# Kernel optimization log

Hardware: AMD Instinct MI355X
Metric: run time of the kernel (lower is better)

Reference implementation:

```python
import math
import jax, jax.numpy as jnp
from jax import lax
import numpy as np

D_MODEL = 1024
BATCH = 2
SEQ = 8192
DEPTH = 2

NORM_EPS = 1e-6
MASK_VALUE = -1e30
D_FF = 2816
N_BRANCHES = 4
BRANCH_WIDTH = 512

HG_HEADS = 4
HG_KDIM = 128
HG_VDIM = BRANCH_WIDTH // HG_HEADS
HG_CHUNK = 64

S5_GROUP = 16
S5_GROUPS = BRANCH_WIDTH // S5_GROUP
S5_STATE = 64
S5_DT_MIN = 1e-3
S5_DT_MAX = 1e-1

CONV_CH = BRANCH_WIDTH
CONV_WIDTH = 31

ATT_HEAD_DIM = 128
ATT_CONFIGS = ((128, 1), (512, 4), (2048, 16))
ATT_GROUPS = len(ATT_CONFIGS)
ATT_HEADS_PER_GROUP = BRANCH_WIDTH // ATT_HEAD_DIM
ATT_HEADS = ATT_GROUPS * ATT_HEADS_PER_GROUP
ATT_QBLOCK = 128
ROPE_THETA = 500000.0
ROPE_DIM = ATT_HEAD_DIM // 4

IN_SPLITS = (HG_HEADS * HG_KDIM, HG_HEADS * HG_KDIM, HG_HEADS * HG_VDIM, HG_HEADS * HG_VDIM,
             BRANCH_WIDTH, 2 * CONV_CH, 3 * ATT_HEADS * ATT_HEAD_DIM, N_BRANCHES * D_MODEL)
IN_WIDTH = int(sum(IN_SPLITS))
IN_SPLIT_POINTS = tuple(int(v) for v in np.cumsum(IN_SPLITS)[:-1])


def _rmsnorm(x, gain):
    xf = x.astype(jnp.float32)
    y = xf * lax.rsqrt(jnp.mean(xf * xf, axis=-1, keepdims=True) + NORM_EPS)
    return (y * gain.astype(jnp.float32)).astype(x.dtype)


def _layernorm(x, gain, bias):
    xf = x.astype(jnp.float32)
    xc = xf - jnp.mean(xf, axis=-1, keepdims=True)
    var = jnp.mean(xc * xc, axis=-1, keepdims=True)
    y = xc * lax.rsqrt(var + NORM_EPS) * gain.astype(jnp.float32) + bias.astype(jnp.float32)
    return y.astype(x.dtype)


def _swiglu(x, w_gate, w_up, w_down):
    return (jax.nn.silu(x @ w_gate) * (x @ w_up)) @ w_down


def _hgrn2(q, f, i, g, lb, gnorm):
    f32 = jnp.float32
    Bsz, L, _ = q.shape
    n_chunks = L // HG_CHUNK
    f = f.astype(f32)
    lb = lb.astype(f32)
    qf = jax.nn.silu(q.astype(f32)) * (HG_KDIM ** -0.5)
    kf = (1.0 - lb) * jax.nn.sigmoid(-f)
    logf = jnp.log(lb + (1.0 - lb) * jax.nn.sigmoid(f))

    def heads(t, d):
        return t.reshape(Bsz, n_chunks, HG_CHUNK, HG_HEADS, d).transpose(1, 0, 3, 2, 4)

    qs, ks, gs = heads(qf, HG_KDIM), heads(kf, HG_KDIM), heads(logf, HG_KDIM)
    vs = heads(i.astype(f32), HG_VDIM)
    causal = jnp.tril(jnp.ones((HG_CHUNK, HG_CHUNK), dtype=bool))[:, :, None]

    def chunk_step(state, inp):
        qc, kc, vc, gc = inp
        b = jnp.cumsum(gc, axis=2)
        o_inter = jnp.einsum('bhck,bhkv->bhcv', qc * jnp.exp(b), state)
        rel = b[:, :, :, None, :] - b[:, :, None, :, :]
        decay = jnp.where(causal, jnp.exp(jnp.minimum(rel, 0.0)), 0.0)
        att = jnp.einsum('bhtk,bhsk,bhtsk->bhts', qc, kc, decay)
        o_intra = jnp.einsum('bhts,bhsv->bhtv', att, vc)
        b_last = b[:, :, -1:, :]
        new_state = jnp.exp(b_last[:, :, 0, :])[..., None] * state + jnp.einsum(
            'bhsk,bhsv->bhkv', kc * jnp.exp(b_last - b), vc)
        return new_state, o_inter + o_intra

    s0 = jnp.zeros((Bsz, HG_HEADS, HG_KDIM, HG_VDIM), f32)
    _, o = lax.scan(chunk_step, s0, (qs, ks, vs, gs))
    o = o.transpose(1, 0, 3, 2, 4).reshape(Bsz, L, HG_HEADS, HG_VDIM)
    o = o * lax.rsqrt(jnp.mean(o * o, axis=-1, keepdims=True) + NORM_EPS)
    o = o * gnorm.astype(f32).reshape(HG_HEADS, HG_VDIM)
    o = o.reshape(Bsz, L, HG_HEADS * HG_VDIM) * jax.nn.silu(g.astype(f32))
    return o.astype(q.dtype)


def _s5(u, a_re, a_im, log_dt, b_re, b_im, c_re, c_im, d_skip, w_glu):
    f32 = jnp.float32
    Bsz, L, _ = u.shape
    uf = u.astype(f32)
    a_re = a_re.astype(f32)
    a_im = a_im.astype(f32)
    b_re, b_im, c_re, c_im = (t.astype(f32) for t in (b_re, b_im, c_re, c_im))
    dt = jnp.exp(log_dt.astype(f32))[:, None]
    mag = jnp.exp(a_re * dt)
    ab_re = mag * jnp.cos(a_im * dt)
    ab_im = mag * jnp.sin(a_im * dt)
    den = a_re * a_re + a_im * a_im
    zr = ((ab_re - 1.0) * a_re + ab_im * a_im) / den
    zi = (ab_im * a_re - (ab_re - 1.0) * a_im) / den
    bb_re = zr[..., None] * b_re - zi[..., None] * b_im
    bb_im = zr[..., None] * b_im + zi[..., None] * b_re
    ug = uf.reshape(Bsz, L, S5_GROUPS, S5_GROUP)
    bu_re = jnp.einsum('blgc,gpc->blgp', ug, bb_re)
    bu_im = jnp.einsum('blgc,gpc->blgp', ug, bb_im)
    abar_re = jnp.broadcast_to(ab_re, bu_re.shape)
    abar_im = jnp.broadcast_to(ab_im, bu_im.shape)

    def combine(e1, e2):
        a1r, a1i, b1r, b1i = e1
        a2r, a2i, b2r, b2i = e2
        return (a2r * a1r - a2i * a1i, a2r * a1i + a2i * a1r,
                a2r * b1r - a2i * b1i + b2r, a2r * b1i + a2i * b1r + b2i)

    _, _, xr, xi = lax.associative_scan(combine, (abar_re, abar_im, bu_re, bu_im), axis=1)
    y = jnp.einsum('blgp,gcp->blgc', xr, c_re) - jnp.einsum('blgp,gcp->blgc', xi, c_im)
    y = y.reshape(Bsz, L, BRANCH_WIDTH) + d_skip.astype(f32) * uf
    z = jax.nn.gelu(y)
    za, zg = jnp.split(z @ w_glu.astype(f32), 2, axis=-1)
    return (za * jax.nn.sigmoid(zg)).astype(u.dtype)


def _conformer_conv(u, conv_w, conv_b, ln_g, ln_b):
    a, b = jnp.split(u, 2, axis=-1)
    z = a * jax.nn.sigmoid(b)
    z = lax.conv_general_dilated(
        z, conv_w[:, None, :].astype(z.dtype), window_strides=(1,),
        padding=((CONV_WIDTH - 1, 0),), dimension_numbers=('NWC', 'WIO', 'NWC'),
        feature_group_count=CONV_CH) + conv_b
    z = _layernorm(z, ln_g, ln_b)
    return jax.nn.silu(z)


def _partial_rope(x, positions):
    half = ROPE_DIM // 2
    inv_freq = ROPE_THETA ** (-jnp.arange(half, dtype=jnp.float32) / half)
    ang = positions.astype(jnp.float32)[..., None] * inv_freq
    cos = jnp.cos(ang)[:, :, None, :]
    sin = jnp.sin(ang)[:, :, None, :]
    xr = x[..., :ROPE_DIM].astype(jnp.float32)
    x1, x2 = xr[..., :half], xr[..., half:]
    rot = jnp.concatenate([x1 * cos - x2 * sin, x2 * cos + x1 * sin], axis=-1)
    return jnp.concatenate([rot.astype(x.dtype), x[..., ROPE_DIM:]], axis=-1)


def _strided_window_attention(q, k, v, window, dilation):
    f32 = jnp.float32
    Bsz, L, H, Dh = q.shape
    span = window // dilation
    n_sub = L // dilation
    nb = -(-n_sub // ATT_QBLOCK)
    pad = nb * ATT_QBLOCK - n_sub

    def gather(t):
        t = t.reshape(Bsz, n_sub, dilation, H, Dh).transpose(0, 2, 3, 1, 4)
        t = jnp.pad(t, ((0, 0), (0, 0), (0, 0), (0, pad), (0, 0)))
        return t.reshape(Bsz, dilation, H, nb, ATT_QBLOCK, Dh)

    def with_prev(t):
        prev = jnp.pad(t, ((0, 0), (0, 0), (0, 0), (1, 0), (0, 0), (0, 0)))[:, :, :, :-1]
        return jnp.concatenate([prev, t], axis=4)

    qb = gather(q)
    kk = with_prev(gather(k))
    vv = with_prev(gather(v))
    s = jnp.einsum('brhnqe,brhnke->brhnqk', qb, kk,
                   preferred_element_type=f32) * (Dh ** -0.5)
    qi = jnp.arange(ATT_QBLOCK)[:, None]
    kj = jnp.arange(2 * ATT_QBLOCK)[None, :]
    rel = ATT_QBLOCK + qi - kj
    band = (rel >= 0) & (rel <= span)
    not_first = jnp.arange(nb)[:, None, None] > 0
    valid = band[None] & (not_first | (kj[None] >= ATT_QBLOCK))
    s = jnp.where(valid, s, MASK_VALUE)
    lse = jax.nn.logsumexp(s, axis=-1)
    p = jnp.where(valid, jnp.exp(s - lse[..., None]), 0.0)
    o = jnp.einsum('brhnqk,brhnke->brhnqe', p, vv.astype(f32))
    o = o.reshape(Bsz, dilation, H, nb * ATT_QBLOCK, Dh)[:, :, :, :n_sub]
    o = o.transpose(0, 3, 1, 2, 4).reshape(Bsz, L, H, Dh)
    lse = lse.reshape(Bsz, dilation, H, nb * ATT_QBLOCK)[:, :, :, :n_sub]
    lse = lse.transpose(0, 3, 1, 2).reshape(Bsz, L, H)
    return o, lse


def _dilated_attention(qkv, positions):
    Bsz, L, _ = qkv.shape
    qkv = qkv.reshape(Bsz, L, 3, ATT_HEADS, ATT_HEAD_DIM)
    q = _partial_rope(qkv[:, :, 0], positions)
    k = _partial_rope(qkv[:, :, 1], positions)
    v = qkv[:, :, 2]
    outs, lses = [], []
    for gi, (window, dilation) in enumerate(ATT_CONFIGS):
        sl = slice(gi * ATT_HEADS_PER_GROUP, (gi + 1) * ATT_HEADS_PER_GROUP)
        o, lse = _strided_window_attention(q[:, :, sl], k[:, :, sl], v[:, :, sl], window, dilation)
        outs.append(o)
        lses.append(lse)
    w = jax.nn.softmax(jnp.stack(lses, axis=0), axis=0)
    out = jnp.sum(w[..., None] * jnp.stack(outs, axis=0), axis=0)
    return out.reshape(Bsz, L, ATT_HEADS_PER_GROUP * ATT_HEAD_DIM).astype(qkv.dtype)


def setup_inputs(seed: int = 0) -> dict:
    key = jax.random.key(seed)
    ks = iter(jax.random.split(key, 48))
    f32 = jnp.float32

    def nrm(shape, scale):
        return scale * jax.random.normal(next(ks), shape, f32)

    def gain(shape):
        return 1.0 + nrm(shape, 0.01)

    x = jax.random.normal(next(ks), (BATCH, SEQ, D_MODEL), f32)
    offsets = jax.random.randint(next(ks), (BATCH, 1), 0, 4096)
    positions = (offsets + jnp.arange(SEQ)[None, :]).astype(jnp.int32)
    a_im_base = jnp.pi * jnp.arange(S5_STATE, dtype=f32)
    return {
        'x': x,
        'positions': positions,
        'ffn1_norm': gain((DEPTH, D_MODEL)),
        'ffn1_w_gate': nrm((DEPTH, D_MODEL, D_FF), D_MODEL ** -0.5),
        'ffn1_w_up': nrm((DEPTH, D_MODEL, D_FF), D_MODEL ** -0.5),
        'ffn1_w_down': nrm((DEPTH, D_FF, D_MODEL), D_FF ** -0.5),
        'mix_norm': gain((DEPTH, D_MODEL)),
        'w_in': nrm((DEPTH, D_MODEL, IN_WIDTH), D_MODEL ** -0.5),
        'hg_lb_logits': nrm((DEPTH, HG_HEADS * HG_KDIM), 0.1),
        'hg_gnorm': gain((DEPTH, HG_HEADS * HG_VDIM)),
        's5_a_re': -0.5 + nrm((DEPTH, S5_GROUPS, S5_STATE), 0.01),
        's5_a_im': a_im_base + nrm((DEPTH, S5_GROUPS, S5_STATE), 0.01),
        's5_log_dt': jax.random.uniform(next(ks), (DEPTH, S5_GROUPS), f32,
                                        math.log(S5_DT_MIN), math.log(S5_DT_MAX)),
        's5_b_re': nrm((DEPTH, S5_GROUPS, S5_STATE, S5_GROUP), (2 * S5_GROUP) ** -0.5),
        's5_b_im': nrm((DEPTH, S5_GROUPS, S5_STATE, S5_GROUP), (2 * S5_GROUP) ** -0.5),
        's5_c_re': nrm((DEPTH, S5_GROUPS, S5_GROUP, S5_STATE), (2 * S5_STATE) ** -0.5),
        's5_c_im': nrm((DEPTH, S5_GROUPS, S5_GROUP, S5_STATE), (2 * S5_STATE) ** -0.5),
        's5_d': nrm((DEPTH, BRANCH_WIDTH), 1.0),
        's5_w_glu': nrm((DEPTH, BRANCH_WIDTH, 2 * BRANCH_WIDTH), BRANCH_WIDTH ** -0.5),
# ... rest of the reference not shown
```

## Files before the change

kernel.hip:

```cpp
#include <hip/hip_runtime.h>
#include <hip/hip_cooperative_groups.h>
#include <cstdio>
#include <cstdint>
namespace cg = cooperative_groups;

#define LAS __attribute__((address_space(3)))
typedef unsigned short bf16_t;
typedef short bf16x8 __attribute__((ext_vector_type(8)));
typedef float f32x4 __attribute__((ext_vector_type(4)));
typedef float f32x2 __attribute__((ext_vector_type(2)));
typedef unsigned u32x4 __attribute__((ext_vector_type(4)));
typedef unsigned u32x2 __attribute__((ext_vector_type(2)));

constexpr int BATCH = 2, SEQ = 8192, TOK = BATCH * SEQ, DM = 1024, DFF = 2816, NLAYER = 2, INW = 12288;
constexpr float NORM_EPS = 1e-6f;

__device__ __forceinline__ unsigned f2bf(float f) { unsigned u = __builtin_bit_cast(unsigned, f); return (u + 0x7fffu + ((u >> 16) & 1u)) >> 16; }
__device__ __forceinline__ float bf2f(unsigned b) { return __builtin_bit_cast(float, b << 16); }
__device__ __forceinline__ unsigned pk2(float lo, float hi) { return f2bf(lo) | (f2bf(hi) << 16); }
__device__ __forceinline__ float bflo(unsigned w) { return __builtin_bit_cast(float, w << 16); }
__device__ __forceinline__ float bfhi(unsigned w) { return __builtin_bit_cast(float, w & 0xffff0000u); }
__device__ __forceinline__ float sigm(float x) { return 1.f / (1.f + __expf(-x)); }
__device__ __forceinline__ float siluf(float x) { return x / (1.f + __expf(-x)); }
__device__ __forceinline__ float gelu_tanh(float x) { const float y = 0.7978845608028654f * (x + 0.044715f * x * x * x); const float t = 1.f - 2.f / (1.f + __expf(2.f * y)); return 0.5f * x * (1.f + t); }
// ... 41 lines not shown
    __device__ __forceinline__ void done(const Unit&) const {}
};
struct S5eOrder {
    int G, c;
    __device__ __forceinline__ bool next(int i, Unit& u) const {
        const long L = (long)i * G + c; if (L >= 64) return false;
        const int g = (int)L >> 1, pm = (int)L & 1; u.pm = pm; u.pn = 0; u.grp = g;
        u.aoff = ((size_t)(g * 512 + pm * 256) * 640 + 128) * 2; u.boff = (size_t)g * 256 * 512 * 2; return true;
    }
    __device__ __forceinline__ void a_ready(const Unit&) const {}
    __device__ __forceinline__ void done(const Unit&) const {}
};
struct S5mOrder {
    int G, c;
    __device__ __forceinline__ bool next(int i, Unit& u) const {
        const long L = (long)i * G + c; if (L >= 128) return false;
        const int g = (int)L >> 2, pm = ((int)L >> 1) & 1, pn = (int)L & 1; u.pm = pm; u.pn = pn; u.grp = g;
        u.aoff = (size_t)(g * 512 + pm * 256) * 640 * 2; u.boff = (size_t)(g * 512 + pn * 256) * 640 * 2; return true;
    }
    __device__ __forceinline__ void a_ready(const Unit&) const {}
    __device__ __forceinline__ void done(const Unit&) const {}
};

__device__ __forceinline__ unsigned cvt_pk_bf16(float lo, float hi) { unsigned r; asm volatile("v_cvt_pk_bf16_f32 %0, %1, %2" : "=v"(r) : "v"(lo), "v"(hi)); return r; }
__device__ __forceinline__ u32x4 pack8(const f32x4& v0, const f32x4& v1) { u32x4 w; w.x = cvt_pk_bf16(v0[0], v0[1]); w.y = cvt_pk_bf16(v0[2], v0[3]); w.z = cvt_pk_bf16(v1[0], v1[1]); w.w = cvt_pk_bf16(v1[2], v1[3]); return w; }

template <int MODE> struct EpiGated {
    static constexpr bool PERM = true, AFTER_DRAIN = false;
    bf16_t* O; int ldo; const float* ssq;
    __device__ __forceinline__ void operator()(const f32x4 (&acc)[2][2][4][2], const Unit& u, int wr, int wc, int fr, int fq) const {
        const int row0 = u.pm * BM + wr * 64 + fr, col0 = u.pn * 128 + wc * 32 + 8 * fq;
#pragma unroll
        for (int ai = 0; ai < 2; ++ai)
#pragma unroll
            for (int m = 0; m < 4; ++m) { const int row = row0 + ai * HALF + m * 16; bf16_t* rowp = O + (size_t)row * ldo + col0;
                const float rs = ssq ? rsqrtf(ssq[row] * (1.f / DM) + NORM_EPS) : 1.f;
                f32x4 v[2];
#pragma unroll
                for (int n = 0; n < 2; ++n)
#pragma unroll
                    for (int j = 0; j < 4; ++j) { const float a = acc[ai][0][m][n][j] * rs, b = acc[ai][1][m][n][j] * rs; v[n][j] = (MODE == 0) ? siluf(a) * b : a * sigm(b); }
                *(u32x4*)rowp = pack8(v[0], v[1]); asm volatile("" ::: "memory"); }
    }
};
struct EpiResid {
    static constexpr bool PERM = false, AFTER_DRAIN = false;
    const float* base; float* out; float scale; bf16_t* xn; float* ssq;
// ... 246 lines not shown
constexpr size_t WS_CTL = 0;
constexpr size_t WS_SSQ = 64 * 1024;
constexpr size_t WS_ROPE = 1 * MiB;
constexpr size_t WS_LSE = 3 * MiB;
constexpr size_t WS_HGD = 4 * MiB;
constexpr size_t WS_A32 = WS_HGD + 768 * 1024;
constexpr size_t WS_S5E = 5 * MiB;
constexpr size_t WS_W = 13 * MiB;
constexpr size_t W_GU1 = WS_W, W_D1 = W_GU1 + 11 * MiB, W_GU2 = W_D1 + 11 * MiB / 2, W_D2 = W_GU2 + 11 * MiB;
constexpr size_t W_C1 = WS_W + 33 * MiB, W_C2 = W_C1 + 7 * MiB, W_GATE = W_C2 + 9 * MiB, W_BR = W_GATE + 8 * MiB, W_OUT = W_BR + 4 * MiB, W_GLU = W_OUT + 2 * MiB;
constexpr size_t W_S5M = W_GLU + 1 * MiB, W_S5E = W_S5M + 20 * MiB;
constexpr size_t WS_XN = 105 * MiB;
constexpr size_t WS_Y = 137 * MiB;
constexpr size_t WS_MERGED = 201 * MiB;
constexpr size_t WS_R = 233 * MiB;
constexpr size_t R_HQ = WS_R, R_S5A = WS_R + 64 * MiB, R_CONV = WS_R + 84 * MiB, R_HST = WS_R + 116 * MiB;
constexpr size_t R_QKV = WS_R, R_HBUF = WS_R, R_BALL = WS_R;
constexpr size_t WS_END = 381 * MiB;
static_assert(W_S5E + 8 * MiB <= WS_XN && W_D2 + 11 * MiB / 2 <= W_C1, "weight map");
constexpr size_t QKV_WHICH = (size_t)24 * SEQ * 128;

constexpr int LDS_BYTES = 151552;
constexpr int NWAVES = 8, NTHREADS = 512;

struct Args { const float* in[30]; float* out; unsigned char* ws; int ph_lo, ph_hi; };

struct Ctx {
    LAS unsigned char* lds; int tid, lane, wave, G, bid, zo;
    const float* const* in; float* out; unsigned char* ws;
};
#define INP(c, k) ((c).in[(k) + (c).zo])

template <int MT, int NT, int KT>
__device__ __forceinline__ void wave_mma(f32x4 (&acc)[MT][NT], const LAS bf16_t* A, int lda, const LAS bf16_t* Bt, int ldb, int lane) {
    const int r = lane & 15, q = lane >> 4;
#pragma unroll
    for (int kk = 0; kk < KT; ++kk) {
        bf16x8 a[MT], b[NT];
#pragma unroll
        for (int mt = 0; mt < MT; ++mt) a[mt] = *(const LAS bf16x8*)(A + (mt * 16 + r) * lda + kk * 32 + q * 8);
#pragma unroll
        for (int nt = 0; nt < NT; ++nt) b[nt] = *(const LAS bf16x8*)(Bt + (nt * 16 + r) * ldb + kk * 32 + q * 8);
#pragma unroll
        for (int mt = 0; mt < MT; ++mt)
#pragma unroll
            for (int nt = 0; nt < NT; ++nt) acc[mt][nt] = __builtin_amdgcn_mfma_f32_16x16x32_bf16(a[mt], b[nt], acc[mt][nt], 0, 0, 0);
// ... 119 lines not shown
}

__device__ __forceinline__ void phase_norm_in(const Ctx& c, const float* x, bf16_t* xn, float* ssq) {
    const int gw = c.bid * NWAVES + c.wave, NGW = c.G * NWAVES;
    for (int row = gw; row < TOK; row += NGW) {
        const f32x4* xr = (const f32x4*)(x + (size_t)row * DM) + c.lane; f32x4 v[4]; float s = 0.f;
#pragma unroll
        for (int j = 0; j < 4; ++j) { v[j] = xr[64 * j]; s += (v[j][0] * v[j][0] + v[j][1] * v[j][1]) + (v[j][2] * v[j][2] + v[j][3] * v[j][3]); }
        s = wave_sum(s); if (c.lane == 0) ssq[row] = s;
        u32x2* o = (u32x2*)(xn + (size_t)row * DM) + c.lane;
#pragma unroll
        for (int j = 0; j < 4; ++j) { u32x2 w; w.x = pk2(v[j][0], v[j][1]); w.y = pk2(v[j][2], v[j][3]); o[64 * j] = w; }
    }
}
__device__ __forceinline__ void phase_final_norm(const Ctx& c, float* x, const float* gain, const float* ssq) {
    const int gw = c.bid * NWAVES + c.wave, NGW = c.G * NWAVES;
    for (int row = gw; row < TOK; row += NGW) {
        f32x4* xr = (f32x4*)(x + (size_t)row * DM) + c.lane; const float rs = rsqrtf(ssq[row] * (1.f / DM) + NORM_EPS);
#pragma unroll
        for (int j = 0; j < 4; ++j) { const f32x4 gn = ((const f32x4*)gain)[c.lane + 64 * j]; xr[64 * j] = xr[64 * j] * rs * gn; }
    }
}

__device__ __forceinline__ void phase_conv(const Ctx& c, int l) {
    LAS float* z = (LAS float*)c.lds; LAS float* red = z + 62 * 512;
    const bf16_t* cin = (const bf16_t*)(c.ws + R_CONV); bf16_t* yc = (bf16_t*)(c.ws + WS_Y) + (size_t)2 * TOK * 512;
    const int ch = c.tid;
    const float* cw = INP(c, 19) + (size_t)l * 31 * 512; const float cb = INP(c, 20)[l * 512 + ch], lg = INP(c, 21)[l * 512 + ch], lb = INP(c, 22)[l * 512 + ch];
    float w[31];
#pragma unroll
    for (int j = 0; j < 31; ++j) w[j] = cw[j * 512 + ch];
    for (int unit = c.bid; unit < TOK / 32; unit += c.G) {
        const int b = unit >> 8, t0 = (unit & 255) * 32;
        for (int r = 0; r < 62; ++r) { const int t = t0 - 30 + r; float v = 0.f;
            if (t >= 0) { const bf16_t* rp = cin + (size_t)(b * SEQ + t) * 1024; v = bf2f(rp[ch]) * sigm(bf2f(rp[512 + ch])); }
            z[r * 512 + ch] = v; }
        __syncthreads();
#pragma unroll 1
        for (int blk = 0; blk < 4; ++blk) {
            float zr[38];
#pragma unroll
            for (int i = 0; i < 38; ++i) zr[i] = z[(blk * 8 + i) * 512 + ch];
            float o[8];
#pragma unroll
            for (int tt = 0; tt < 8; ++tt) { float a = cb;
#pragma unroll
                for (int j = 0; j < 31; ++j) a += w[j] * zr[tt + j];
                o[tt] = a; }
            LAS float* rb = red + (blk & 1) * 128;
#pragma unroll
            for (int tt = 0; tt < 8; ++tt) { const float s1 = wave_sum(o[tt]), s2 = wave_sum(o[tt] * o[tt]); if (c.lane == 0) { rb[c.wave * 16 + tt * 2] = s1; rb[c.wave * 16 + tt * 2 + 1] = s2; } }
            __syncthreads();
#pragma unroll
            for (int tt = 0; tt < 8; ++tt) { float s1 = 0.f, s2 = 0.f;
#pragma unroll
                for (int wv = 0; wv < 8; ++wv) { s1 += rb[wv * 16 + tt * 2]; s2 += rb[wv * 16 + tt * 2 + 1]; }
                const float mean = s1 * (1.f / 512.f), var = fmaxf(s2 * (1.f / 512.f) - mean * mean, 0.f), rstd = 1.f / sqrtf(var + NORM_EPS);
                const float y = (o[tt] - mean) * rstd * lg + lb;
                yc[(size_t)(b * SEQ + t0 + blk * 8 + tt) * 512 + ch] = (bf16_t)f2bf(siluf(y)); }
        }
        __syncthreads();
    }
}
#define XB_TMO      128
#define XB_XCNT(j)  (256  + 64 * (j))
#define XB_XSUB(j)  (1280 + 64 * (j))
#define XB_XGEN(j)  (2304 + 64 * (j))
#define XB_TOP      3328
#define XB_TOPGEN   3392
#define XCD_BAR_WORDS 3456
#define XB_SPIN_CAP (1u << 18)

__device__ __forceinline__ unsigned xb_ld(unsigned* p)              { return __hip_atomic_load(p, __ATOMIC_RELAXED, __HIP_MEMORY_SCOPE_AGENT); }
__device__ __forceinline__ unsigned xb_add(unsigned* p, unsigned v) { return __hip_atomic_fetch_add(p, v, __ATOMIC_RELAXED, __HIP_MEMORY_SCOPE_AGENT); }
__device__ __forceinline__ unsigned xb_xcc_id() { return (unsigned)__builtin_amdgcn_s_getreg((3 << 11) | 20) & 0xFu; }
#define XB_SPIN(cond, bar) do { unsigned _sp = 0; while (cond) { __builtin_amdgcn_s_sleep(1); \
    if ((++_sp & 255u) == 0u) { if (xb_ld(&(bar)[XB_TMO])) break; if (_sp > XB_SPIN_CAP) { atomicAdd(&(bar)[XB_TMO], 1u); break; } } } } while (0)

struct XcdBarrier {
    unsigned* bar; unsigned x;
    volatile LAS unsigned* st;
// ... 32 lines not shown
            __builtin_amdgcn_fence(__ATOMIC_RELEASE, "agent");
            asm volatile("s_waitcnt vmcnt(0)" ::: "memory");
            const unsigned og = xb_add(&bar[XB_TOP], 1u);
            const unsigned tg = og / nx;
            if (og + 1u == (tg + 1u) * nx) xb_add(&bar[XB_TOPGEN], 1u);
            else XB_SPIN(xb_ld(&bar[XB_TOPGEN]) == tg, bar);
            __builtin_amdgcn_fence(__ATOMIC_ACQUIRE, "agent");
            xb_add(&bar[XB_XGEN(b.x)], 1u);
            asm volatile("s_waitcnt vmcnt(0)" ::: "memory");
        } else {
            XB_SPIN(xb_ld(&bar[XB_XGEN(b.x)]) == gen, bar);
            __builtin_amdgcn_fence(__ATOMIC_ACQUIRE, "agent");
            asm volatile("s_waitcnt vmcnt(0)" ::: "memory");
        }
    }
    __syncthreads();
}

__device__ __forceinline__ float hg_lb(const Ctx& c, int l, int col) {
    if (l == 0) return 0.f;
    const float z0 = INP(c, 8)[col], z1 = INP(c, 8)[512 + col], m = fmaxf(z0, z1), e0 = expf(z0 - m), e1 = expf(z1 - m);
    return e1 / (e0 + e1);
}
__device__ __forceinline__ void hg_logf(const bf16_t* hf, int row0, int col, float lbv, int k, int rg, LAS float* bL, LAS float* seg, float (&kk)[16]) {
    float run = 0.f;
#pragma unroll
    for (int j = 0; j < 16; ++j) { const int s = rg * 16 + j; const float f = bf2f(hf[(size_t)(row0 + s) * 512 + col]);
        const float ex = expf(-f), sg = 1.f / (1.f + ex);
        const float lf = (lbv == 0.f) ? -log1pf(ex) : logf(lbv + (1.f - lbv) * sg);
        kk[j] = (1.f - lbv) * ex * sg; run += lf; bL[s * 129 + k] = run; }
    seg[rg * 128 + k] = run;
}
__device__ __forceinline__ void hg_load_vT(const bf16_t* hv, int row0, int col, int k, int rg, LAS bf16_t* vT) {
    unsigned w[8];
#pragma unroll
    for (int j = 0; j < 8; ++j) { const unsigned lo = hv[(size_t)(row0 + rg * 16 + 2 * j) * 512 + col], hi = hv[(size_t)(row0 + rg * 16 + 2 * j + 1) * 512 + col]; w[j] = lo | (hi << 16); }
    LAS u32x4* d = (LAS u32x4*)(vT + k * 72 + rg * 16);
    d[0] = (u32x4){w[0], w[1], w[2], w[3]}; d[1] = (u32x4){w[4], w[5], w[6], w[7]};
}
constexpr int HG1_KDT = 35072, HG1_VT = 53504;
__device__ __forceinline__ void phase_hg1(const Ctx& c, int l) {
    LAS float* bL = (LAS float*)c.lds; LAS float* seg = bL + 64 * 129;
    LAS bf16_t* kdT = (LAS bf16_t*)(c.lds + HG1_KDT); LAS bf16_t* vT = (LAS bf16_t*)(c.lds + HG1_VT);
    const bf16_t* hf = (const bf16_t*)(c.ws + R_HQ) + (size_t)TOK * 512; const bf16_t* hv = hf + (size_t)TOK * 512;
    bf16_t* hst = (bf16_t*)(c.ws + R_HST); float* hgd = (float*)(c.ws + WS_HGD);
    const int k = c.tid & 127, rg = c.tid >> 7, r = c.lane & 15, q = c.lane >> 4;
    for (int unit = c.bid; unit < 1024; unit += c.G) {
        const int b = unit >> 9, n = (unit >> 2) & 127, h = unit & 3, row0 = b * SEQ + n * 64, col = h * 128 + k;
        const float lbv = hg_lb(c, l, col);
        float kk[16];
        hg_logf(hf, row0, col, lbv, k, rg, bL, seg, kk);
        hg_load_vT(hv, row0, col, k, rg, vT);
        __syncthreads();
        float pre = 0.f;
        for (int s = 0; s < rg; ++s) pre += seg[s * 128 + k];
        const float blast = (seg[k] + seg[128 + k]) + (seg[256 + k] + seg[384 + k]);
        unsigned w[8];
#pragma unroll
        for (int j = 0; j < 8; ++j) { const int s = rg * 16 + 2 * j;
            const float b0 = bL[s * 129 + k] + pre, b1 = bL[(s + 1) * 129 + k] + pre;
            w[j] = pk2(kk[2 * j] * expf(blast - b0), kk[2 * j + 1] * expf(blast - b1)); }
        { LAS u32x4* d = (LAS u32x4*)(kdT + k * 72 + rg * 16); d[0] = (u32x4){w[0], w[1], w[2], w[3]}; d[1] = (u32x4){w[4], w[5], w[6], w[7]}; }
        if (rg == 0) hgd[unit * 128 + k] = expf(blast);
        __syncthreads();
        f32x4 acc[1][8];
#pragma unroll
        for (int nt = 0; nt < 8; ++nt) acc[0][nt] = (f32x4){0.f, 0.f, 0.f, 0.f};
        wave_mma<1, 8, 2>(acc, vT + (16 * c.wave) * 72, 72, kdT, 72, c.lane);
        bf16_t* dst = hst + (size_t)unit * 16384;
#pragma unroll
        for (int nt = 0; nt < 8; ++nt)
#pragma unroll
            for (int j = 0; j < 4; ++j) dst[(16 * c.wave + 4 * q + j) * 128 + nt * 16 + r] = (bf16_t)f2bf(acc[0][nt][j]);
        __syncthreads();
    }
}
__device__ __forceinline__ void phase_hg2(const Ctx& c) {
    bf16_t* hst = (bf16_t*)(c.ws + R_HST); const float* hgd = (const float*)(c.ws + WS_HGD);
    for (int idx = c.bid * NTHREADS + c.tid; idx < 65536; idx += c.G * NTHREADS) {
        const int bh = idx >> 13, e2 = idx & 8191, b = bh >> 2, h = bh & 3, kc = (e2 * 2) & 127;
        float s0 = 0.f, s1 = 0.f;
        for (int n0 = 0; n0 < 128; n0 += 8) {
            unsigned u[8]; f32x2 d[8];
#pragma unroll
            for (int i = 0; i < 8; ++i) { const int unit = (b * 128 + n0 + i) * 4 + h; u[i] = ((const unsigned*)(hst + (size_t)unit * 16384))[e2]; d[i] = *(const f32x2*)(hgd + unit * 128 + kc); }
#pragma unroll
            for (int i = 0; i < 8; ++i) { const int unit = (b * 128 + n0 + i) * 4 + h; ((unsigned*)(hst + (size_t)unit * 16384))[e2] = pk2(s0, s1);
                s0 = d[i][0] * s0 + bflo(u[i]); s1 = d[i][1] * s1 + bfhi(u[i]); }
        }
    }
}
constexpr int HG3_QD = 35072, HG3_ST = 52480, HG3_QT = 87296, HG3_KT = 104704, HG3_P = 122112, HG3_VT = 131328;
static_assert(HG3_VT + 128 * 72 * 2 <= LDS_BYTES, "hg3 LDS map");
__device__ __forceinline__ void phase_hg3(const Ctx& c, int l) {
    LAS float* bL = (LAS float*)c.lds; LAS float* seg = bL + 64 * 129;
    LAS bf16_t* qd = (LAS bf16_t*)(c.lds + HG3_QD); LAS bf16_t* ST = (LAS bf16_t*)(c.lds + HG3_ST); LAS bf16_t* qt = (LAS bf16_t*)(c.lds + HG3_QT);
    LAS bf16_t* kt = (LAS bf16_t*)(c.lds + HG3_KT); LAS bf16_t* P = (LAS bf16_t*)(c.lds + HG3_P); LAS bf16_t* vT = (LAS bf16_t*)(c.lds + HG3_VT);
    const bf16_t* hq = (const bf16_t*)(c.ws + R_HQ); const bf16_t* hf = hq + (size_t)TOK * 512; const bf16_t* hv = hf + (size_t)TOK * 512; const bf16_t* hg = hv + (size_t)TOK * 512;
    const bf16_t* hst = (const bf16_t*)(c.ws + R_HST); bf16_t* ya = (bf16_t*)(c.ws + WS_Y);
    const float* gnorm = INP(c, 9) + l * 512;
    const int k = c.tid & 127, rg = c.tid >> 7, r = c.lane & 15, q = c.lane >> 4, w = c.wave;
    for (int unit = c.bid; unit < 1024; unit += c.G) {
        const int b = unit >> 9, n = (unit >> 2) & 127, h = unit & 3, row0 = b * SEQ + n * 64, col = h * 128 + k;
        const float lbv = hg_lb(c, l, col);
        float kk[16];
        hg_logf(hf, row0, col, lbv, k, rg, bL, seg, kk);
        hg_load_vT(hv, row0, col, k, rg, vT);
#pragma unroll
        for (int i = 0; i < 4; ++i) { const int id = c.tid + NTHREADS * i, v = id >> 4, cc = id & 15;
            *(LAS u32x4*)(ST + v * 136 + cc * 8) = *(const u32x4*)(hst + (size_t)unit * 16384 + v * 128 + cc * 8); }
        __syncthreads();
        float pre = 0.f;
        for (int s = 0; s < rg; ++s) pre += seg[s * 128 + k];
        const float bref = bL[31 * 129 + k] + seg[k];
#pragma unroll
        for (int j = 0; j < 16; ++j) { const int s = rg * 16 + j; const float bv = bL[s * 129 + k] + pre;
            const float qf = siluf(bf2f(hq[(size_t)(row0 + s) * 512 + col])) * 0.08838834764831845f;
            qd[s * 136 + k] = (bf16_t)f2bf(qf * expf(bv));
            qt[s * 136 + k] = (bf16_t)f2bf(qf * expf(fminf(bv - bref, 80.f)));
            kt[s * 136 + k] = (bf16_t)f2bf(kk[j] * expf(fminf(bref - bv, 80.f))); }
        __syncthreads();
        {
            f32x4 a2[1][2] = {{(f32x4){0.f, 0.f, 0.f, 0.f}, (f32x4){0.f, 0.f, 0.f, 0.f}}};
            wave_mma<1, 2, 4>(a2, qt + (16 * (w >> 1)) * 136, 136, kt + (32 * (w & 1)) * 136, 136, c.lane);
#pragma unroll
            for (int nt = 0; nt < 2; ++nt)
#pragma unroll
                for (int j = 0; j < 4; ++j) { const int t = 16 * (w >> 1) + 4 * q + j, s = 32 * (w & 1) + nt * 16 + r; P[t * 72 + s] = (bf16_t)f2bf(s <= t ? a2[0][nt][j] : 0.f); }
        }
        __syncthreads();
        {
            f32x4 a4[1][4];
#pragma unroll
            for (int nt = 0; nt < 4; ++nt) a4[0][nt] = (f32x4){0.f, 0.f, 0.f, 0.f};
            wave_mma<1, 4, 4>(a4, qd + (16 * (w >> 1)) * 136, 136, ST + (64 * (w & 1)) * 136, 136, c.lane);
            wave_mma<1, 4, 2>(a4, P + (16 * (w >> 1)) * 72, 72, vT + (64 * (w & 1)) * 72, 72, c.lane);
#pragma unroll
            for (int nt = 0; nt < 4; ++nt)
#pragma unroll
                for (int j = 0; j < 4; ++j) bL[(16 * (w >> 1) + 4 * q + j) * 129 + 64 * (w & 1) + nt * 16 + r] = a4[0][nt][j];
        }
        __syncthreads();
        {
            const int t = c.tid >> 3, v0 = (c.tid & 7) * 16; float o[16]; float ss = 0.f;
#pragma unroll
            for (int e = 0; e < 16; ++e) { o[e] = bL[t * 129 + v0 + e]; ss += o[e] * o[e]; }
            ss += __shfl_xor(ss, 1); ss += __shfl_xor(ss, 2); ss += __shfl_xor(ss, 4);
            const float rs = 1.f / sqrtf(ss * (1.f / 128.f) + NORM_EPS);
            const bf16_t* gp = hg + (size_t)(row0 + t) * 512 + h * 128 + v0; const u32x4 g0 = *(const u32x4*)gp, g1 = *(const u32x4*)(gp + 8);
            const unsigned gw[8] = {g0.x, g0.y, g0.z, g0.w, g1.x, g1.y, g1.z, g1.w}; unsigned ow[8];
#pragma unroll
            for (int e = 0; e < 8; ++e) { const float ga = bflo(gw[e]), gb = bfhi(gw[e]);
                ow[e] = pk2(o[2 * e] * rs * gnorm[h * 128 + v0 + 2 * e] * siluf(ga), o[2 * e + 1] * rs * gnorm[h * 128 + v0 + 2 * e + 1] * siluf(gb)); }
            bf16_t* yp = ya + (size_t)(row0 + t) * 512 + h * 128 + v0;
            *(u32x4*)yp = (u32x4){ow[0], ow[1], ow[2], ow[3]}; *(u32x4*)(yp + 8) = (u32x4){ow[4], ow[5], ow[6], ow[7]};
        }
        __syncthreads();
    }
}

__device__ __forceinline__ void phase_s5scan(const Ctx& c) {
    const int idx = c.bid * NTHREADS + c.tid;
    if (idx >= 4096) return;
    const int b = idx >> 11, g = (idx >> 6) & 31, p = idx & 63;
    const float* a32 = (const float*)(c.ws + WS_A32) + (g * 64 + p) * 2; const float ar = a32[0], ai = a32[1];
    bf16_t* s5A = (bf16_t*)(c.ws + R_S5A); const float* E = (const float*)(c.ws + WS_S5E);
    float xr = 0.f, xi = 0.f;
    for (int n0 = 0; n0 < 256; n0 += 8) {
        float er[8], ei[8];
#pragma unroll
        for (int i = 0; i < 8; ++i) { const size_t row = (size_t)g * 512 + b * 256 + n0 + i; er[i] = E[row * 128 + p]; ei[i] = E[row * 128 + 64 + p]; }
#pragma unroll
        for (int i = 0; i < 8; ++i) { const size_t row = (size_t)g * 512 + b * 256 + n0 + i; s5A[row * 640 + p] = (bf16_t)f2bf(xr); s5A[row * 640 + 64 + p] = (bf16_t)f2bf(xi);
            const float nr = ar * xr - ai * xi + er[i], ni = ar * xi + ai * xr + ei[i]; xr = nr; xi = ni; }
    }
}

constexpr int AT_K = 17408, AT_VT = 69632, AT_S = 120832;
static_assert(AT_S + 32 * 196 * 4 <= LDS_BYTES, "attention LDS map");
__device__ __forceinline__ float wave_max(float v) {
#pragma unroll
    for (int o = 1; o < 64; o <<= 1) v = fmaxf(v, __shfl_xor(v, o));
    return v;
}
__device__ __forceinline__ void attn_stage_rope(LAS bf16_t* dst, const bf16_t* src, const f32x2* rope_b, int first, int nrows, int sh, int res, int tid) {
    for (int id = tid; id < nrows * 16; id += NTHREADS) {
        const int row = id >> 4, cc = id & 15, idx = first + row; u32x4 v = (u32x4){0u, 0u, 0u, 0u};
        if (idx >= 0) { const int tok = (idx << sh) + res; const bf16_t* rp = src + (size_t)tok * 128;
            v = *(const u32x4*)(rp + cc * 8);
            if (cc < 4) { const u32x4 pv = *(const u32x4*)(rp + (cc ^ 2) * 8); const f32x4* cs = (const f32x4*)(rope_b + (size_t)tok * 16 + 8 * (cc & 1));
                const unsigned vw[4] = {v.x, v.y, v.z, v.w}, pw[4] = {pv.x, pv.y, pv.z, pv.w}; unsigned ow[4];
#pragma unroll
                for (int e = 0; e < 4; ++e) { const f32x4 t = cs[e];
                    const float x0 = bflo(vw[e]), x1 = bfhi(vw[e]), y0 = bflo(pw[e]), y1 = bfhi(pw[e]);
                    float o0, o1;
                    if (cc < 2) { o0 = x0 * t[0] - y0 * t[1]; o1 = x1 * t[2] - y1 * t[3]; }
// ... 64 lines not shown
    const bf16_t* qkv = (const bf16_t*)(c.ws + R_QKV); const float* lse = (const float*)(c.ws + WS_LSE); bf16_t* yd = (bf16_t*)(c.ws + WS_Y) + (size_t)3 * TOK * 512;
    for (int id = c.bid * NTHREADS + c.tid; id < TOK * 64; id += c.G * NTHREADS) {
        const int row = id >> 6, hp = (id >> 4) & 3, cc = id & 15, b = row >> 13, t = row & 8191;
        float lw[3]; u32x4 ov[3];
#pragma unroll
        for (int g = 0; g < 3; ++g) { const int bh = b * 12 + g * 4 + hp; lw[g] = lse[(size_t)bh * SEQ + t]; ov[g] = *(const u32x4*)(qkv + ((size_t)bh * SEQ + t) * 128 + cc * 8); }
        const float m = fmaxf(lw[0], fmaxf(lw[1], lw[2])); float e[3], s = 0.f;
#pragma unroll
        for (int g = 0; g < 3; ++g) { e[g] = __expf(lw[g] - m); s += e[g]; }
        const float inv = 1.f / s; float o[8];
#pragma unroll
        for (int i = 0; i < 8; ++i) o[i] = 0.f;
#pragma unroll
        for (int g = 0; g < 3; ++g) { const float wg = e[g] * inv; const unsigned vw[4] = {ov[g].x, ov[g].y, ov[g].z, ov[g].w};
#pragma unroll
            for (int i = 0; i < 4; ++i) { o[2 * i] += wg * bflo(vw[i]); o[2 * i + 1] += wg * bfhi(vw[i]); } }
        *(u32x4*)(yd + (size_t)row * 512 + hp * 128 + cc * 8) = (u32x4){pk2(o[0], o[1]), pk2(o[2], o[3]), pk2(o[4], o[5]), pk2(o[6], o[7])};
    }
}

#ifndef MK_REP
#define MK_REP -1
#endif
constexpr int XB_LDS_OFF = 151040;
constexpr int PH_PER_LAYER = 15, PH_SEQ = PH_PER_LAYER + (MK_REP >= 0 ? 1 : 0), N_PHASES = NLAYER * PH_SEQ + 1;
#ifndef MK_MASK
#define MK_MASK 0xFFFFF
#endif
#ifndef MK_CG_SYNC
#define MK_CG_SYNC 0
#endif
#ifndef MK_SPLIT
#define MK_SPLIT 0
#endif

template <class Epi> __device__ __forceinline__ void run_gemm(const Ctx& c, const bf16_t* A, int lda, const bf16_t* Bt, int ldb, int K, int N, const Epi& E) {
    pg8::Gemm g{A, Bt, lda, ldb, K}; pg8::StaticOrder S; S.init(TOK, N, c.G, c.bid, lda, ldb);
    int t_ = c.tid; asm volatile("" : "+v"(t_));
    pg8::gemm_phase<Epi, pg8::StaticOrder, true, true>(c.lds, g, S, E, t_);
}

__global__ void __launch_bounds__(NTHREADS, 2) hgpm_fwd(Args args) {
    extern __shared__ __attribute__((aligned(16))) unsigned char lds_raw[];
    Ctx c; c.lds = (LAS unsigned char*)lds_raw; c.G = gridDim.x; c.bid = blockIdx.x; c.in = args.in;
    volatile LAS unsigned* xb_st = (volatile LAS unsigned*)(c.lds + XB_LDS_OFF);
    if (threadIdx.x < 4) xb_st[threadIdx.x] = 0u;
    __syncthreads();
// ... 72 lines not shown
```

Before: 3.644 ms.

## Vectorize conv and HGRN2 tile loads, restructure conv LayerNorm, use fast intrinsics

```diff
diff --git a/kernel.hip b/kernel.hip
--- a/kernel.hip
+++ b/kernel.hip
@@ -87,7 +87,8 @@
     __device__ __forceinline__ void done(const Unit&) const {}
 };
 
-__device__ __forceinline__ unsigned cvt_pk_bf16(float lo, float hi) { unsigned r; asm volatile("v_cvt_pk_bf16_f32 %0, %1, %2" : "=v"(r) : "v"(lo), "v"(hi)); return r; }
+typedef __bf16 bf16x2_t __attribute__((ext_vector_type(2)));
+__device__ __forceinline__ unsigned cvt_pk_bf16(float lo, float hi) { const f32x2 v = {lo, hi}; const bf16x2_t b = __builtin_convertvector(v, bf16x2_t); return __builtin_bit_cast(unsigned, b); }
 __device__ __forceinline__ u32x4 pack8(const f32x4& v0, const f32x4& v1) { u32x4 w; w.x = cvt_pk_bf16(v0[0], v0[1]); w.y = cvt_pk_bf16(v0[2], v0[3]); w.z = cvt_pk_bf16(v1[0], v1[1]); w.w = cvt_pk_bf16(v1[2], v1[3]); return w; }
 
 template <int MODE> struct EpiGated {
@@ -380,6 +381,7 @@
 
 constexpr int LDS_BYTES = 151552;
 constexpr int NWAVES = 8, NTHREADS = 512;
+constexpr int XB_LDS_OFF = 151040;
 
 struct Args { const float* in[30]; float* out; unsigned char* ws; int ph_lo, ph_hi; };
 
@@ -545,8 +547,10 @@
     }
 }
 
+constexpr int CV_OB = 62 * 512 * 4, CV_ST = CV_OB + 8 * 512 * 4;
+static_assert(CV_ST + 64 <= XB_LDS_OFF, "conv LDS map");
 __device__ __forceinline__ void phase_conv(const Ctx& c, int l) {
-    LAS float* z = (LAS float*)c.lds; LAS float* red = z + 62 * 512;
+    LAS float* z = (LAS float*)c.lds; LAS float* ob = (LAS float*)(c.lds + CV_OB); LAS float* st = (LAS float*)(c.lds + CV_ST);
     const bf16_t* cin = (const bf16_t*)(c.ws + R_CONV); bf16_t* yc = (bf16_t*)(c.ws + WS_Y) + (size_t)2 * TOK * 512;
     const int ch = c.tid;
     const float* cw = INP(c, 19) + (size_t)l * 31 * 512; const float cb = INP(c, 20)[l * 512 + ch], lg = INP(c, 21)[l * 512 + ch], lb = INP(c, 22)[l * 512 + ch];
@@ -555,9 +559,19 @@
     for (int j = 0; j < 31; ++j) w[j] = cw[j * 512 + ch];
     for (int unit = c.bid; unit < TOK / 32; unit += c.G) {
         const int b = unit >> 8, t0 = (unit & 255) * 32;
-        for (int r = 0; r < 62; ++r) { const int t = t0 - 30 + r; float v = 0.f;
-            if (t >= 0) { const bf16_t* rp = cin + (size_t)(b * SEQ + t) * 1024; v = bf2f(rp[ch]) * sigm(bf2f(rp[512 + ch])); }
-            z[r * 512 + ch] = v; }
+        {
+            u32x4 av[8], bv[8];
+#pragma unroll
+            for (int i = 0; i < 8; ++i) { const int id = c.tid + NTHREADS * i, r = id >> 6, cc = id & 63, t = t0 - 30 + r;
+                av[i] = (u32x4){0u, 0u, 0u, 0u}; bv[i] = av[i];
+                if (r < 62 && t >= 0) { const bf16_t* rp = cin + (size_t)(b * SEQ + t) * 1024 + cc * 8; av[i] = *(const u32x4*)rp; bv[i] = *(const u32x4*)(rp + 512); } }
+#pragma unroll
+            for (int i = 0; i < 8; ++i) { const int id = c.tid + NTHREADS * i, r = id >> 6, cc = id & 63;
+                if (r < 62) { const unsigned aw[4] = {av[i].x, av[i].y, av[i].z, av[i].w}, bw[4] = {bv[i].x, bv[i].y, bv[i].z, bv[i].w}; f32x4 z0, z1;
+                    z0[0] = bflo(aw[0]) * sigm(bflo(bw[0])); z0[1] = bfhi(aw[0]) * sigm(bfhi(bw[0])); z0[2] = bflo(aw[1]) * sigm(bflo(bw[1])); z0[3] = bfhi(aw[1]) * sigm(bfhi(bw[1]));
+                    z1[0] = bflo(aw[2]) * sigm(bflo(bw[2])); z1[1] = bfhi(aw[2]) * sigm(bfhi(bw[2])); z1[2] = bflo(aw[3]) * sigm(bflo(bw[3])); z1[3] = bfhi(aw[3]) * sigm(bfhi(bw[3]));
+                    *(LAS f32x4*)(z + r * 512 + cc * 8) = z0; *(LAS f32x4*)(z + r * 512 + cc * 8 + 4) = z1; } }
+        }
         __syncthreads();
 #pragma unroll 1
         for (int blk = 0; blk < 4; ++blk) {
@@ -569,17 +583,19 @@
             for (int tt = 0; tt < 8; ++tt) { float a = cb;
 #pragma unroll
                 for (int j = 0; j < 31; ++j) a += w[j] * zr[tt + j];
-                o[tt] = a; }
-            LAS float* rb = red + (blk & 1) * 128;
-#pragma unroll
-            for (int tt = 0; tt < 8; ++tt) { const float s1 = wave_sum(o[tt]), s2 = wave_sum(o[tt] * o[tt]); if (c.lane == 0) { rb[c.wave * 16 + tt * 2] = s1; rb[c.wave * 16 + tt * 2 + 1] = s2; } }
+                o[tt] = a; ob[tt * 512 + ch] = a; }
             __syncthreads();
-#pragma unroll
-            for (int tt = 0; tt < 8; ++tt) { float s1 = 0.f, s2 = 0.f;
-#pragma unroll
-                for (int wv = 0; wv < 8; ++wv) { s1 += rb[wv * 16 + tt * 2]; s2 += rb[wv * 16 + tt * 2 + 1]; }
-                const float mean = s1 * (1.f / 512.f), var = fmaxf(s2 * (1.f / 512.f) - mean * mean, 0.f), rstd = 1.f / sqrtf(var + NORM_EPS);
-                const float y = (o[tt] - mean) * rstd * lg + lb;
+            {
+                float s1 = 0.f, s2 = 0.f;
+#pragma unroll
+                for (int j = 0; j < 8; ++j) { const float v = ob[c.wave * 512 + c.lane + 64 * j]; s1 += v; s2 += v * v; }
+                s1 = wave_sum(s1); s2 = wave_sum(s2);
+                const float mean = s1 * (1.f / 512.f), var = fmaxf(s2 * (1.f / 512.f) - mean * mean, 0.f);
+                if (c.lane == 0) { st[c.wave * 2] = mean; st[c.wave * 2 + 1] = rsqrtf(var + NORM_EPS); }
+            }
+            __syncthreads();
+#pragma unroll
+            for (int tt = 0; tt < 8; ++tt) { const float y = (o[tt] - st[tt * 2]) * st[tt * 2 + 1] * lg + lb;
                 yc[(size_t)(b * SEQ + t0 + blk * 8 + tt) * 512 + ch] = (bf16_t)f2bf(siluf(y)); }
         }
         __syncthreads();
@@ -658,26 +674,34 @@
     const float z0 = INP(c, 8)[col], z1 = INP(c, 8)[512 + col], m = fmaxf(z0, z1), e0 = expf(z0 - m), e1 = expf(z1 - m);
     return e1 / (e0 + e1);
 }
-__device__ __forceinline__ void hg_logf(const bf16_t* hf, int row0, int col, float lbv, int k, int rg, LAS float* bL, LAS float* seg, float (&kk)[16]) {
+__device__ __forceinline__ unsigned short bf1(float x) { return (unsigned short)(pg8::cvt_pk_bf16(x, x) & 0xffffu); }
+__device__ __forceinline__ void hg_stage_tile(const bf16_t* src, int row0, int h, LAS bf16_t* dst, int tid) {
+#pragma unroll
+    for (int i = 0; i < 2; ++i) { const int id = tid + NTHREADS * i, s = id >> 4, cc = id & 15;
+        *(LAS u32x4*)(dst + s * 136 + cc * 8) = *(const u32x4*)(src + (size_t)(row0 + s) * 512 + h * 128 + cc * 8); }
+}
+__device__ __forceinline__ void hg_logf(const LAS bf16_t* fr, float lbv, int k, int rg, LAS float* bL, LAS float* seg, float (&kk)[16]) {
     float run = 0.f;
 #pragma unroll
-    for (int j = 0; j < 16; ++j) { const int s = rg * 16 + j; const float f = bf2f(hf[(size_t)(row0 + s) * 512 + col]);
-        const float ex = expf(-f), sg = 1.f / (1.f + ex);
-        const float lf = (lbv == 0.f) ? -log1pf(ex) : logf(lbv + (1.f - lbv) * sg);
+    for (int j = 0; j < 16; ++j) { const int s = rg * 16 + j; const float f = bf2f(fr[s * 136 + k]);
+        const float ex = __expf(-f), sg = __builtin_amdgcn_rcpf(1.f + ex);
+        const float lf = __logf(lbv + (1.f - lbv) * sg);
         kk[j] = (1.f - lbv) * ex * sg; run += lf; bL[s * 129 + k] = run; }
     seg[rg * 128 + k] = run;
 }
-__device__ __forceinline__ void hg_load_vT(const bf16_t* hv, int row0, int col, int k, int rg, LAS bf16_t* vT) {
-    unsigned w[8];
-#pragma unroll
-    for (int j = 0; j < 8; ++j) { const unsigned lo = hv[(size_t)(row0 + rg * 16 + 2 * j) * 512 + col], hi = hv[(size_t)(row0 + rg * 16 + 2 * j + 1) * 512 + col]; w[j] = lo | (hi << 16); }
-    LAS u32x4* d = (LAS u32x4*)(vT + k * 72 + rg * 16);
-    d[0] = (u32x4){w[0], w[1], w[2], w[3]}; d[1] = (u32x4){w[4], w[5], w[6], w[7]};
-}
-constexpr int HG1_KDT = 35072, HG1_VT = 53504;
+__device__ __forceinline__ void hg_load_vT(const bf16_t* hv, int row0, int h, LAS bf16_t* vT, int wave, int lane) {
+    u32x4 v[2];
+#pragma unroll
+    for (int i = 0; i < 2; ++i) v[i] = *(const u32x4*)(hv + (size_t)(row0 + lane) * 512 + h * 128 + (wave + 8 * i) * 8);
+#pragma unroll
+    for (int i = 0; i < 2; ++i) { const int cc = wave + 8 * i; const unsigned vw[4] = {v[i].x, v[i].y, v[i].z, v[i].w};
+#pragma unroll
+        for (int e = 0; e < 4; ++e) { vT[(cc * 8 + 2 * e) * 72 + lane] = (bf16_t)(vw[e] & 0xffffu); vT[(cc * 8 + 2 * e + 1) * 72 + lane] = (bf16_t)(vw[e] >> 16); } }
+}
+constexpr int HG1_KDT = 35072, HG1_VT = 53504, HG1_FR = 71936;
 __device__ __forceinline__ void phase_hg1(const Ctx& c, int l) {
     LAS float* bL = (LAS float*)c.lds; LAS float* seg = bL + 64 * 129;
-    LAS bf16_t* kdT = (LAS bf16_t*)(c.lds + HG1_KDT); LAS bf16_t* vT = (LAS bf16_t*)(c.lds + HG1_VT);
+    LAS bf16_t* kdT = (LAS bf16_t*)(c.lds + HG1_KDT); LAS bf16_t* vT = (LAS bf16_t*)(c.lds + HG1_VT); LAS bf16_t* fr = (LAS bf16_t*)(c.lds + HG1_FR);
     const bf16_t* hf = (const bf16_t*)(c.ws + R_HQ) + (size_t)TOK * 512; const bf16_t* hv = hf + (size_t)TOK * 512;
     bf16_t* hst = (bf16_t*)(c.ws + R_HST); float* hgd = (float*)(c.ws + WS_HGD);
     const int k = c.tid & 127, rg = c.tid >> 7, r = c.lane & 15, q = c.lane >> 4;
@@ -685,8 +709,10 @@
         const int b = unit >> 9, n = (unit >> 2) & 127, h = unit & 3, row0 = b * SEQ + n * 64, col = h * 128 + k;
         const float lbv = hg_lb(c, l, col);
         float kk[16];
-        hg_logf(hf, row0, col, lbv, k, rg, bL, seg, kk);
-        hg_load_vT(hv, row0, col, k, rg, vT);
+        hg_stage_tile(hf, row0, h, fr, c.tid);
+        hg_load_vT(hv, row0, h, vT, c.wave, c.lane);
+        __syncthreads();
+        hg_logf(fr, lbv, k, rg, bL, seg, kk);
         __syncthreads();
         float pre = 0.f;
         for (int s = 0; s < rg; ++s) pre += seg[s * 128 + k];
@@ -695,9 +721,9 @@
 #pragma unroll
         for (int j = 0; j < 8; ++j) { const int s = rg * 16 + 2 * j;
             const float b0 = bL[s * 129 + k] + pre, b1 = bL[(s + 1) * 129 + k] + pre;
-            w[j] = pk2(kk[2 * j] * expf(blast - b0), kk[2 * j + 1] * expf(blast - b1)); }
+            w[j] = pg8::cvt_pk_bf16(kk[2 * j] * __expf(blast - b0), kk[2 * j + 1] * __expf(blast - b1)); }
         { LAS u32x4* d = (LAS u32x4*)(kdT + k * 72 + rg * 16); d[0] = (u32x4){w[0], w[1], w[2], w[3]}; d[1] = (u32x4){w[4], w[5], w[6], w[7]}; }
-        if (rg == 0) hgd[unit * 128 + k] = expf(blast);
+        if (rg == 0) hgd[unit * 128 + k] = __expf(blast);
         __syncthreads();
         f32x4 acc[1][8];
 #pragma unroll
@@ -707,7 +733,7 @@
 #pragma unroll
         for (int nt = 0; nt < 8; ++nt)
 #pragma unroll
-            for (int j = 0; j < 4; ++j) dst[(16 * c.wave + 4 * q + j) * 128 + nt * 16 + r] = (bf16_t)f2bf(acc[0][nt][j]);
+            for (int j = 0; j < 4; ++j) dst[(16 * c.wave + 4 * q + j) * 128 + nt * 16 + r] = bf1(acc[0][nt][j]);
         __syncthreads();
     }
 }
@@ -716,12 +742,12 @@
     for (int idx = c.bid * NTHREADS + c.tid; idx < 65536; idx += c.G * NTHREADS) {
         const int bh = idx >> 13, e2 = idx & 8191, b = bh >> 2, h = bh & 3, kc = (e2 * 2) & 127;
         float s0 = 0.f, s1 = 0.f;
-        for (int n0 = 0; n0 < 128; n0 += 8) {
-            unsigned u[8]; f32x2 d[8];
-#pragma unroll
-            for (int i = 0; i < 8; ++i) { const int unit = (b * 128 + n0 + i) * 4 + h; u[i] = ((const unsigned*)(hst + (size_t)unit * 16384))[e2]; d[i] = *(const f32x2*)(hgd + unit * 128 + kc); }
-#pragma unroll
-            for (int i = 0; i < 8; ++i) { const int unit = (b * 128 + n0 + i) * 4 + h; ((unsigned*)(hst + (size_t)unit * 16384))[e2] = pk2(s0, s1);
+        for (int n0 = 0; n0 < 128; n0 += 16) {
+            unsigned u[16]; f32x2 d[16];
+#pragma unroll
+            for (int i = 0; i < 16; ++i) { const int unit = (b * 128 + n0 + i) * 4 + h; u[i] = ((const unsigned*)(hst + (size_t)unit * 16384))[e2]; d[i] = *(const f32x2*)(hgd + unit * 128 + kc); }
+#pragma unroll
+            for (int i = 0; i < 16; ++i) { const int unit = (b * 128 + n0 + i) * 4 + h; ((unsigned*)(hst + (size_t)unit * 16384))[e2] = pk2(s0, s1);
                 s0 = d[i][0] * s0 + bflo(u[i]); s1 = d[i][1] * s1 + bfhi(u[i]); }
         }
     }
@@ -740,21 +766,24 @@
         const int b = unit >> 9, n = (unit >> 2) & 127, h = unit & 3, row0 = b * SEQ + n * 64, col = h * 128 + k;
         const float lbv = hg_lb(c, l, col);
         float kk[16];
-        hg_logf(hf, row0, col, lbv, k, rg, bL, seg, kk);
-        hg_load_vT(hv, row0, col, k, rg, vT);
+        hg_stage_tile(hf, row0, h, qt, c.tid);
+        hg_stage_tile(hq, row0, h, kt, c.tid);
+        hg_load_vT(hv, row0, h, vT, c.wave, c.lane);
 #pragma unroll
         for (int i = 0; i < 4; ++i) { const int id = c.tid + NTHREADS * i, v = id >> 4, cc = id & 15;
             *(LAS u32x4*)(ST + v * 136 + cc * 8) = *(const u32x4*)(hst + (size_t)unit * 16384 + v * 128 + cc * 8); }
+        __syncthreads();
+        hg_logf(qt, lbv, k, rg, bL, seg, kk);
         __syncthreads();
         float pre = 0.f;
         for (int s = 0; s < rg; ++s) pre += seg[s * 128 + k];
         const float bref = bL[31 * 129 + k] + seg[k];
 #pragma unroll
         for (int j = 0; j < 16; ++j) { const int s = rg * 16 + j; const float bv = bL[s * 129 + k] + pre;
-            const float qf = siluf(bf2f(hq[(size_t)(row0 + s) * 512 + col])) * 0.08838834764831845f;
-            qd[s * 136 + k] = (bf16_t)f2bf(qf * expf(bv));
-            qt[s * 136 + k] = (bf16_t)f2bf(qf * expf(fminf(bv - bref, 80.f)));
-            kt[s * 136 + k] = (bf16_t)f2bf(kk[j] * expf(fminf(bref - bv, 80.f))); }
+            const float qf = siluf(bf2f(kt[s * 136 + k])) * 0.08838834764831845f;
+            qd[s * 136 + k] = bf1(qf * __expf(bv));
+            qt[s * 136 + k] = bf1(qf * __expf(fminf(bv - bref, 80.f)));
+            kt[s * 136 + k] = bf1(kk[j] * __expf(fminf(bref - bv, 80.f))); }
         __syncthreads();
         {
             f32x4 a2[1][2] = {{(f32x4){0.f, 0.f, 0.f, 0.f}, (f32x4){0.f, 0.f, 0.f, 0.f}}};
@@ -762,7 +791,7 @@
 #pragma unroll
             for (int nt = 0; nt < 2; ++nt)
 #pragma unroll
-                for (int j = 0; j < 4; ++j) { const int t = 16 * (w >> 1) + 4 * q + j, s = 32 * (w & 1) + nt * 16 + r; P[t * 72 + s] = (bf16_t)f2bf(s <= t ? a2[0][nt][j] : 0.f); }
+                for (int j = 0; j < 4; ++j) { const int t = 16 * (w >> 1) + 4 * q + j, s = 32 * (w & 1) + nt * 16 + r; P[t * 72 + s] = bf1(s <= t ? a2[0][nt][j] : 0.f); }
         }
         __syncthreads();
         {
@@ -787,7 +816,7 @@
             const unsigned gw[8] = {g0.x, g0.y, g0.z, g0.w, g1.x, g1.y, g1.z, g1.w}; unsigned ow[8];
 #pragma unroll
             for (int e = 0; e < 8; ++e) { const float ga = bflo(gw[e]), gb = bfhi(gw[e]);
-                ow[e] = pk2(o[2 * e] * rs * gnorm[h * 128 + v0 + 2 * e] * siluf(ga), o[2 * e + 1] * rs * gnorm[h * 128 + v0 + 2 * e + 1] * siluf(gb)); }
+                ow[e] = pg8::cvt_pk_bf16(o[2 * e] * rs * gnorm[h * 128 + v0 + 2 * e] * siluf(ga), o[2 * e + 1] * rs * gnorm[h * 128 + v0 + 2 * e + 1] * siluf(gb)); }
             bf16_t* yp = ya + (size_t)(row0 + t) * 512 + h * 128 + v0;
             *(u32x4*)yp = (u32x4){ow[0], ow[1], ow[2], ow[3]}; *(u32x4*)(yp + 8) = (u32x4){ow[4], ow[5], ow[6], ow[7]};
         }
@@ -802,12 +831,12 @@
     const float* a32 = (const float*)(c.ws + WS_A32) + (g * 64 + p) * 2; const float ar = a32[0], ai = a32[1];
     bf16_t* s5A = (bf16_t*)(c.ws + R_S5A); const float* E = (const float*)(c.ws + WS_S5E);
     float xr = 0.f, xi = 0.f;
-    for (int n0 = 0; n0 < 256; n0 += 8) {
-        float er[8], ei[8];
-#pragma unroll
-        for (int i = 0; i < 8; ++i) { const size_t row = (size_t)g * 512 + b * 256 + n0 + i; er[i] = E[row * 128 + p]; ei[i] = E[row * 128 + 64 + p]; }
-#pragma unroll
-        for (int i = 0; i < 8; ++i) { const size_t row = (size_t)g * 512 + b * 256 + n0 + i; s5A[row * 640 + p] = (bf16_t)f2bf(xr); s5A[row * 640 + 64 + p] = (bf16_t)f2bf(xi);
+    for (int n0 = 0; n0 < 256; n0 += 32) {
+        float er[32], ei[32];
+#pragma unroll
+        for (int i = 0; i < 32; ++i) { const size_t row = (size_t)g * 512 + b * 256 + n0 + i; er[i] = E[row * 128 + p]; ei[i] = E[row * 128 + 64 + p]; }
+#pragma unroll
+        for (int i = 0; i < 32; ++i) { const size_t row = (size_t)g * 512 + b * 256 + n0 + i; s5A[row * 640 + p] = (bf16_t)f2bf(xr); s5A[row * 640 + 64 + p] = (bf16_t)f2bf(xi);
             const float nr = ar * xr - ai * xi + er[i], ni = ar * xi + ai * xr + ei[i]; xr = nr; xi = ni; }
     }
 }
@@ -918,7 +947,6 @@
 #ifndef MK_REP
 #define MK_REP -1
 #endif
-constexpr int XB_LDS_OFF = 151040;
 constexpr int PH_PER_LAYER = 15, PH_SEQ = PH_PER_LAYER + (MK_REP >= 0 ? 1 : 0), N_PHASES = NLAYER * PH_SEQ + 1;
 #ifndef MK_MASK
 #define MK_MASK 0xFFFFF
```

Result: faster. 3.445 ms (-5.5%).
